# Optimization experiments

Measured on AMD Instinct MI355X. Metric: run time of the kernel, lower is better.

Reference implementation:

```python
"""Hybrid bidirectional encoder block (Hymba-style parallel head groups).

One layer:  h = RMSNorm(x);  [q|k|v|u] = h @ W_in  (one combined input projection)
  head group A (half the mixing width, 8 heads x 64): 2-D neighbourhood attention over the
      token grid (row = t // 64, col = t % 64), window min(8, ROWS) x 16 clamped inside the grid,
      per-head QK RMS-norm, learned per-head relative-position bias over the 2-D offset.
  head group B (other half, 4 channel groups x 128): multi-scale centred mean pooling
      (windows 2/4/8/16, cumulative-sum form, border windows average valid positions only)
      minus the token, per-group linear map, learned per-channel scale.
  x = x + concat(A, B) @ W_out;   x = x + SwiGLU(RMSNorm(x)).
Inputs: x (BATCH, SEQ, D_MODEL) float32 plus per-layer parameters stacked on a leading DEPTH axis.
Output: (BATCH, SEQ, D_MODEL).
"""
import jax, jax.numpy as jnp
from jax import lax

D_MODEL = 1024
BATCH = 16
SEQ = 4096
DEPTH = 1

GRID_W = 64
NA_WIDTH = D_MODEL // 2
NA_HEADS = 8
NA_HEAD_DIM = NA_WIDTH // NA_HEADS
WIN_ROWS_MAX = 8
WIN_COLS = 16
POOL_WIDTH = D_MODEL - NA_WIDTH
POOL_WINDOWS = (2, 4, 8, 16)
POOL_GROUPS = len(POOL_WINDOWS)
POOL_GROUP_DIM = POOL_WIDTH // POOL_GROUPS
MIX_WIDTH = NA_WIDTH + POOL_WIDTH
IN_WIDTH = 3 * NA_WIDTH + POOL_WIDTH
D_FF = -(-8 * D_MODEL // (3 * 256)) * 256
EPS = 1e-6


def rms_norm(x, g):
    xf = x.astype(jnp.float32)
    y = xf * lax.rsqrt(jnp.mean(xf * xf, axis=-1, keepdims=True) + EPS)
    return (y * g.astype(jnp.float32)).astype(x.dtype)


def neighbourhood_attention(q, k, v, rpb):
    B, T, H, Dh = q.shape
    rows = T // GRID_W
    wr = min(WIN_ROWS_MAX, rows)
    q = q.reshape(B, rows, GRID_W, H, Dh)
    k = k.reshape(B, rows, GRID_W, H, Dh)
    v = v.reshape(B, rows, GRID_W, H, Dh)
    row_start = jnp.clip(jnp.arange(rows) - wr // 2, 0, rows - wr)
    cols = jnp.arange(GRID_W)
    col_idx = jnp.clip(cols - WIN_COLS // 2, 0, GRID_W - WIN_COLS)[:, None] + jnp.arange(WIN_COLS)
    col_rel = col_idx - cols[:, None] + (WIN_COLS - 1)
    rpb_cols = rpb.astype(jnp.float32)[:, :, col_rel]
    scale = Dh ** -0.5

    def one_row(r):
        rs = row_start[r]
        kb = lax.dynamic_slice_in_dim(k, rs, wr, axis=1)
        vb = lax.dynamic_slice_in_dim(v, rs, wr, axis=1)
        kg = kb[:, :, col_idx]
        vg = vb[:, :, col_idx]
        qr = lax.dynamic_index_in_dim(q, r, axis=1, keepdims=False)
        row_rel = rs + jnp.arange(wr) - r + (WIN_ROWS_MAX - 1)
        bias = jnp.transpose(rpb_cols[:, row_rel], (0, 2, 1, 3))
        s = jnp.einsum('bqhd,bwqkhd->bhqwk', qr, kg,
                       preferred_element_type=jnp.float32) * scale + bias[None]
        p = jax.nn.softmax(s.reshape(B, H, GRID_W, wr * WIN_COLS), axis=-1)
        p = p.reshape(B, H, GRID_W, wr, WIN_COLS).astype(v.dtype)
        return jnp.einsum('bhqwk,bwqkhd->bqhd', p, vg)

    out = lax.map(one_row, jnp.arange(rows))
    return jnp.moveaxis(out, 0, 1).reshape(B, T, H * Dh)


def multiscale_pool(u, w_pool, pool_scale):
    B, T, C = u.shape
    uf = u.astype(jnp.float32)
    csum = jnp.concatenate([jnp.zeros((B, 1, C), jnp.float32), jnp.cumsum(uf, axis=1)], axis=1)
    t = jnp.arange(T)
    outs = []
    for g, w in enumerate(POOL_WINDOWS):
        sl = slice(g * POOL_GROUP_DIM, (g + 1) * POOL_GROUP_DIM)
        lo = jnp.clip(t - w // 2, 0, T)
        hi = jnp.clip(t + w // 2, 0, T)
        cg = csum[:, :, sl]
        mean = (cg[:, hi] - cg[:, lo]) / (hi - lo).astype(jnp.float32)[:, None]
        outs.append(mean - uf[:, :, sl])
    d = jnp.stack(outs, axis=2).astype(u.dtype)
    y = jnp.einsum('btgc,gcd->btgd', d, w_pool).reshape(B, T, C)
    return y * pool_scale


def setup_inputs(seed: int = 0) -> dict:
    key = jax.random.key(seed)
    ks = jax.random.split(key, 14)
    f32 = jnp.float32
    nrm = lambda k, shape, fan_in: jax.random.normal(k, shape, f32) * fan_in ** -0.5
    gain = lambda k, shape: 1.0 + 0.02 * jax.random.normal(k, shape, f32)
    return {
        "x": jax.random.normal(ks[0], (BATCH, SEQ, D_MODEL), f32),
        "norm1_g": gain(ks[1], (DEPTH, D_MODEL)),
        "w_in": nrm(ks[2], (DEPTH, D_MODEL, IN_WIDTH), D_MODEL),
        "q_norm_g": gain(ks[3], (DEPTH, NA_HEAD_DIM)),
        "k_norm_g": gain(ks[4], (DEPTH, NA_HEAD_DIM)),
        "rpb": 0.1 * jax.random.normal(ks[5], (DEPTH, NA_HEADS, 2 * WIN_ROWS_MAX - 1, 2 * WIN_COLS - 1), f32),
        "w_pool": nrm(ks[6], (DEPTH, POOL_GROUPS, POOL_GROUP_DIM, POOL_GROUP_DIM), POOL_GROUP_DIM),
        "pool_scale": gain(ks[7], (DEPTH, POOL_WIDTH)),
        "w_out": nrm(ks[8], (DEPTH, MIX_WIDTH, D_MODEL), MIX_WIDTH),
        "norm2_g": gain(ks[9], (DEPTH, D_MODEL)),
        "w_gate": nrm(ks[10], (DEPTH, D_MODEL, D_FF), D_MODEL),
        "w_up": nrm(ks[11], (DEPTH, D_MODEL, D_FF), D_MODEL),
        "w_down": nrm(ks[12], (DEPTH, D_FF, D_MODEL), D_FF),
    }


def reference(x, norm1_g, w_in, q_norm_g, k_norm_g, rpb, w_pool, pool_scale, w_out,
              norm2_g, w_gate, w_up, w_down):
    B, T, _ = x.shape
    for l in range(DEPTH):
        h = rms_norm(x, norm1_g[l])
        proj = h @ w_in[l]
        q = proj[..., :NA_WIDTH].reshape(B, T, NA_HEADS, NA_HEAD_DIM)
        k = proj[..., NA_WIDTH:2 * NA_WIDTH].reshape(B, T, NA_HEADS, NA_HEAD_DIM)
        v = proj[..., 2 * NA_WIDTH:3 * NA_WIDTH].reshape(B, T, NA_HEADS, NA_HEAD_DIM)
        u = proj[..., 3 * NA_WIDTH:]
        q = rms_norm(q, q_norm_g[l])
        k = rms_norm(k, k_norm_g[l])
        a = neighbourhood_attention(q, k, v, rpb[l])
        p = multiscale_pool(u, w_pool[l], pool_scale[l])
        x = x + jnp.concatenate([a, p], axis=-1) @ w_out[l]
        h2 = rms_norm(x, norm2_g[l])
        x = x + (jax.nn.silu(h2 @ w_gate[l]) * (h2 @ w_up[l])) @ w_down[l]
    return x
```

## Files before the change

kernel.hip:

```cpp
#include <hip/hip_runtime.h>
#include <cstdio>
#include <cstdint>

#define LAS __attribute__((address_space(3)))
#define GAS __attribute__((address_space(1)))
typedef unsigned short bf16_t;
typedef short bf16x8 __attribute__((ext_vector_type(8)));
typedef short s16x4 __attribute__((ext_vector_type(4)));
typedef float f32x4 __attribute__((ext_vector_type(4)));
typedef float f32x2 __attribute__((ext_vector_type(2)));
typedef unsigned u32x4 __attribute__((ext_vector_type(4)));
typedef unsigned u32x2 __attribute__((ext_vector_type(2)));

constexpr int BATCH = 16, SEQ = 4096, D = 1024, M = BATCH * SEQ;
constexpr int NA = 512, NHEAD = 8, HD = 64, NIN = 2048, FF = 2816, NGU = 2 * FF;
constexpr float EPS = 1e-6f;
constexpr float LOG2E = 1.4426950408889634f;

__device__ __forceinline__ unsigned cvt_pk_bf16(float lo, float hi) { unsigned r; asm volatile("v_cvt_pk_bf16_f32 %0, %1, %2" : "=v"(r) : "v"(lo), "v"(hi)); return r; }

namespace pg8 {
constexpr int BM = 256, BK = 64, HALF = 128, HTB = HALF * BK * 2, STAGE_BYTES = 8 * HTB, NXCD = 8, WGM = 8;

__host__ __device__ __forceinline__ int lds_byte(int r, int c) { const int st = (r >> 4) * 2 + (c >> 5), rr = r & 15, cc = c & 31, ob = rr * 64 + cc * 2; return st * 1024 + (ob ^ (((ob >> 9) & 1) << 5)); }
__host__ __device__ __forceinline__ void stage_rc(int b, int& R, int& C) { const int st = b / 1024, sb = b % 1024, swz = sb ^ (((sb >> 9) & 1) << 5); R = (st >> 1) * 16 + swz / 64; C = (st & 1) * 32 + (swz % 64) / 2; }
__host__ __device__ __forceinline__ int perm32(int rho) { const int n = rho >> 4, i = rho & 15; return 8 * (i >> 2) + 4 * n + (i & 3); }

struct Unit { int pm, pn; };
struct Gemm { const bf16_t* A; const bf16_t* Bt; int M, N, K; };

struct StaticOrder {
    int nM, nN, nwg, G, c;
    __host__ __device__ void init(int M_, int N_, int G_, int c_) { nM = M_ / BM; nN = N_ / BM; nwg = nM * nN; G = G_; c = c_; }
    __host__ __device__ bool next(int i, Unit& u) const {
        const long L = (long)i * G + c; if (L >= nwg) return false;
        int wgid = (int)L; { const int q = nwg / NXCD, r = nwg % NXCD, xcd = wgid % NXCD, off = wgid / NXCD; wgid = (xcd < r ? xcd * (q + 1) : r * (q + 1) + (xcd - r) * q) + off; }
        const int nig = WGM * nN, gid = wgid / nig, fm = gid * WGM, gsz = (nM - fm) < WGM ? (nM - fm) : WGM;
        u.pm = fm + ((wgid % nig) % gsz); u.pn = (wgid % nig) / gsz; return true;
    }
    __device__ __forceinline__ void a_ready(const Unit&) const {}
    __device__ __forceinline__ void done(const Unit&) const {}
};

struct RevOrder : StaticOrder {
    __host__ __device__ bool next(int i, Unit& u) const { const bool ok = StaticOrder::next(i, u); if (ok) u.pm = nM - 1 - u.pm; return ok; }
};


struct EpiIn {
    static constexpr bool PERM = true, AFTER_DRAIN = false;
// ... 25 lines not shown
            for (int i = 0; i < 8; ++i) ss[i] += __shfl_xor(ss[i], 32);
#pragma unroll
            for (int i = 0; i < 8; ++i) { const int ai = i >> 2, m = i & 3;
                bf16_t* rowp = base + (size_t)(ai * HALF + m * 16) * rstride;
                const float r = __builtin_amdgcn_rsqf(ss[i] * (1.0f / 64.0f) + EPS);
#pragma unroll
                for (int bj = 0; bj < 2; ++bj) {
                    const f32x4 v0 = acc[ai][bj][m][0] * r * gv[bj][0], v1 = acc[ai][bj][m][1] * r * gv[bj][1];
                    u32x4 w; w.x = cvt_pk_bf16(v0[0], v0[1]); w.y = cvt_pk_bf16(v0[2], v0[3]); w.z = cvt_pk_bf16(v1[0], v1[1]); w.w = cvt_pk_bf16(v1[2], v1[3]);
                    *(u32x4*)(rowp + bj * 32) = w; }
            }
        } else {
#pragma unroll
            for (int ai = 0; ai < 2; ++ai)
#pragma unroll
                for (int m = 0; m < 4; ++m) {
                    bf16_t* rowp = base + (size_t)(ai * HALF + m * 16) * rstride;
#pragma unroll
                    for (int bj = 0; bj < 2; ++bj) {
                        const f32x4 v0 = acc[ai][bj][m][0], v1 = acc[ai][bj][m][1];
                        u32x4 w; w.x = cvt_pk_bf16(v0[0], v0[1]); w.y = cvt_pk_bf16(v0[2], v0[3]); w.z = cvt_pk_bf16(v1[0], v1[1]); w.w = cvt_pk_bf16(v1[2], v1[3]);
                        *(u32x4*)(rowp + bj * 32) = w; }
                }
        }
    }
};

struct EpiOut {
    static constexpr bool PERM = true, AFTER_DRAIN = false;
    const bf16_t* XN; const float* rrow; const float* g1; bf16_t* XB; float* ss;
    __device__ __forceinline__ void operator()(const f32x4 (&acc)[2][2][4][2], const Unit& u, int wr, int wc, int fr, int fq) const {
        const int row0 = u.pm * BM + wr * 64 + fr, col0 = u.pn * BM + wc * 32 + 8 * fq;
        const size_t off0 = (size_t)row0 * D + col0;
        const bf16_t* __restrict__ xp = XN + off0; bf16_t* __restrict__ bp = XB + off0;
        f32x4 gi[2][2];
#pragma unroll
        for (int bj = 0; bj < 2; ++bj)
#pragma unroll
            for (int n = 0; n < 2; ++n) { const f32x4 gv = *(const f32x4*)(g1 + col0 + bj * HALF + 4 * n);
                gi[bj][n] = (f32x4){__builtin_amdgcn_rcpf(gv[0]), __builtin_amdgcn_rcpf(gv[1]), __builtin_amdgcn_rcpf(gv[2]), __builtin_amdgcn_rcpf(gv[3])}; }
        u32x4 xa[8][2]; float rr[8], part[8];
#pragma unroll
        for (int i = 0; i < 8; ++i) rr[i] = rrow[row0 + (i >> 2) * HALF + (i & 3) * 16];
#define EO_LOAD(i) do { const size_t o_ = (size_t)(((i) >> 2) * HALF + ((i) & 3) * 16) * D; xa[i][0] = *(const u32x4*)(xp + o_); xa[i][1] = *(const u32x4*)(xp + o_ + HALF); } while (0)
        EO_LOAD(0); EO_LOAD(1); EO_LOAD(2); EO_LOAD(3);
        asm volatile("" ::: "memory");
#pragma unroll
        for (int i = 0; i < 8; ++i) { const int ai = i >> 2, m = i & 3; const size_t o_ = (size_t)(ai * HALF + m * 16) * D; float p = 0.f;
#pragma unroll
            for (int bj = 0; bj < 2; ++bj) { const u32x4 w_ = xa[i][bj];
                const f32x4 x0 = {__builtin_bit_cast(float, w_.x << 16), __builtin_bit_cast(float, w_.x & 0xffff0000u), __builtin_bit_cast(float, w_.y << 16), __builtin_bit_cast(float, w_.y & 0xffff0000u)};
                const f32x4 x1 = {__builtin_bit_cast(float, w_.z << 16), __builtin_bit_cast(float, w_.z & 0xffff0000u), __builtin_bit_cast(float, w_.w << 16), __builtin_bit_cast(float, w_.w & 0xffff0000u)};
                const f32x4 v0 = acc[ai][bj][m][0] + x0 * (gi[bj][0] * rr[i]), v1 = acc[ai][bj][m][1] + x1 * (gi[bj][1] * rr[i]);
                u32x4 w; w.x = cvt_pk_bf16(v0[0], v0[1]); w.y = cvt_pk_bf16(v0[2], v0[3]); w.z = cvt_pk_bf16(v1[0], v1[1]); w.w = cvt_pk_bf16(v1[2], v1[3]);
                *(u32x4*)(bp + o_ + bj * HALF) = w;
                p += (v0[0] * v0[0] + v0[1] * v0[1]) + (v0[2] * v0[2] + v0[3] * v0[3]) + (v1[0] * v1[0] + v1[1] * v1[1]) + (v1[2] * v1[2] + v1[3] * v1[3]); }
            part[i] = p;
            if (i + 4 < 8) { EO_LOAD((i + 4) & 7); }
            asm volatile("" ::: "memory"); }
#undef EO_LOAD
#pragma unroll
        for (int i = 0; i < 8; ++i) part[i] += __shfl_xor(part[i], 16);
#pragma unroll
        for (int i = 0; i < 8; ++i) part[i] += __shfl_xor(part[i], 32);
        if (fq == 0) {
#pragma unroll
            for (int i = 0; i < 8; ++i) atomicAdd(ss + row0 + (i >> 2) * HALF + (i & 3) * 16, part[i]);
        }
    }
};

struct EpiGU {
    static constexpr bool PERM = true, AFTER_DRAIN = false;
    bf16_t* ACT; const float* ss;
    __device__ __forceinline__ void operator()(const f32x4 (&acc)[2][2][4][2], const Unit& u, int wr, int wc, int fr, int fq) const {
        const int row0 = u.pm * BM + wr * 64 + fr, col0 = u.pn * HALF + wc * 32 + 8 * fq;
        float sv[8];
#pragma unroll
        for (int i = 0; i < 8; ++i) sv[i] = ss[row0 + (i >> 2) * HALF + (i & 3) * 16];
        asm volatile("" ::: "memory");
#pragma unroll
        for (int i = 0; i < 8; ++i) { const int ai = i >> 2, m = i & 3;
            const float rstd = __builtin_amdgcn_rsqf(sv[i] * (1.0f / (float)D) + EPS), ne = -LOG2E * rstd, r2 = rstd * rstd;
            unsigned w[4];
#pragma unroll
            for (int n = 0; n < 2; ++n)
#pragma unroll
                for (int h = 0; h < 2; ++h) {
                    const f32x2 g = {acc[ai][0][m][n][2 * h], acc[ai][0][m][n][2 * h + 1]}, up = {acc[ai][1][m][n][2 * h], acc[ai][1][m][n][2 * h + 1]};
                    const f32x2 t = g * ne; f32x2 e; e.x = __builtin_amdgcn_exp2f(t.x); e.y = __builtin_amdgcn_exp2f(t.y);
                    const f32x2 d = e + 1.0f; f32x2 r; r.x = __builtin_amdgcn_rcpf(d.x); r.y = __builtin_amdgcn_rcpf(d.y);
                    const f32x2 a = (g * up) * (r * r2);
                    w[2 * n + h] = cvt_pk_bf16(a.x, a.y); }
            *(u32x4*)(ACT + (size_t)(row0 + ai * HALF + m * 16) * FF + col0) = (u32x4){w[0], w[1], w[2], w[3]};
        }
    }
};

struct EpiDown {
    static constexpr bool PERM = true, AFTER_DRAIN = false;
    const bf16_t* XB; float* out;
    __device__ __forceinline__ void operator()(const f32x4 (&acc)[2][2][4][2], const Unit& u, int wr, int wc, int fr, int fq) const {
        const int row0 = u.pm * BM + wr * 64 + fr, col0 = u.pn * BM + wc * 32 + 8 * fq;
        const size_t off0 = (size_t)row0 * D + col0;
        const bf16_t* __restrict__ bp = XB + off0; float* __restrict__ op = out + off0;
        u32x4 xa[8][2];
#define ED_LOAD(i) do { const size_t o_ = (size_t)(((i) >> 2) * HALF + ((i) & 3) * 16) * D; xa[i][0] = *(const u32x4*)(bp + o_); xa[i][1] = *(const u32x4*)(bp + o_ + HALF); } while (0)
        ED_LOAD(0); ED_LOAD(1); ED_LOAD(2); ED_LOAD(3);
        asm volatile("" ::: "memory");
#pragma unroll
        for (int i = 0; i < 8; ++i) { const int ai = i >> 2, m = i & 3; const size_t o_ = (size_t)(ai * HALF + m * 16) * D;
#pragma unroll
            for (int bj = 0; bj < 2; ++bj) { const u32x4 w = xa[i][bj];
                const f32x4 r0 = {__builtin_bit_cast(float, w.x << 16), __builtin_bit_cast(float, w.x & 0xffff0000u), __builtin_bit_cast(float, w.y << 16), __builtin_bit_cast(float, w.y & 0xffff0000u)};
                const f32x4 r1 = {__builtin_bit_cast(float, w.z << 16), __builtin_bit_cast(float, w.z & 0xffff0000u), __builtin_bit_cast(float, w.w << 16), __builtin_bit_cast(float, w.w & 0xffff0000u)};
                *(f32x4*)(op + o_ + bj * HALF) = acc[ai][bj][m][0] + r0; *(f32x4*)(op + o_ + bj * HALF + 4) = acc[ai][bj][m][1] + r1; }
            if (i + 4 < 8) { ED_LOAD((i + 4) & 7); }
            asm volatile("" ::: "memory"); }
#undef ED_LOAD
    }
};

template <class Epi, class Sched, bool ALIGN_EPI = false, bool SP2 = false>
__device__ __forceinline__ void gemm_phase(LAS unsigned char* lds, const Gemm g, const Sched& S, const Epi& E) {
    const int tid = threadIdx.x, wid = __builtin_amdgcn_readfirstlane(tid >> 6), lane = tid & 63, wr = wid >> 2, wc = wid & 3, fr = lane & 15, fq = lane >> 4;
    const int K = g.K, nt = K / BK;
    unsigned voffA[2], voffB[2];
#pragma unroll
    for (int i = 0; i < 2; ++i) { int R, C; stage_rc(tid * 16 + i * 8192, R, C); const int Rb = Epi::PERM ? ((R & ~31) + perm32(R & 31)) : R;
        voffA[i] = (unsigned)(R * K + C) * 2u; voffB[i] = (unsigned)(Rb * K + C) * 2u; }
    const size_t kstep = (size_t)(BK * 2);
    const size_t hstep = (size_t)HALF * K * 2;
    const size_t tstep = 2 * hstep;
    const unsigned ldsw = (unsigned)wid * 1024u;
    const int aoff = lds_byte(wr * 64 + fr, fq * 8), boff = lds_byte(wc * 32 + fr, fq * 8);
#define PG8_SA(b, h) (((b) * 2 + (h)) * HTB)
#define PG8_SB(b, h) ((4 + (b) * 2 + (h)) * HTB)
#define PG8_STAGE(bufoff, gbase, voff) do { _Pragma("unroll") for (int _i = 0; _i < 2; ++_i) \
        __builtin_amdgcn_global_load_lds((const unsigned*)((const char*)(gbase) + (voff)[_i]), (LAS unsigned*)(lds + (bufoff) + ldsw + _i * 8192), 16, 0, 0); } while (0)
#define PG8_LDA(dst, b, h) do { _Pragma("unroll") for (int m = 0; m < 4; ++m) _Pragma("unroll") for (int k = 0; k < 2; ++k) dst[m][k] = *(const LAS bf16x8*)(lds + PG8_SA(b, h) + aoff + m * 2048 + k * 1024); } while (0)
#define PG8_LDB(dst, b, h) do { _Pragma("unroll") for (int n = 0; n < 2; ++n) _Pragma("unroll") for (int k = 0; k < 2; ++k) dst[n][k] = *(const LAS bf16x8*)(lds + PG8_SB(b, h) + boff + n * 2048 + k * 1024); } while (0)
#define PG8_MMA(ai, bj, At, Bt) do { __builtin_amdgcn_s_setprio(1); _Pragma("unroll") for (int m = 0; m < 4; ++m) _Pragma("unroll") for (int n = 0; n < 2; ++n) _Pragma("unroll") for (int k = 0; k < 2; ++k) \
        acc[ai][bj][m][n] = __builtin_amdgcn_mfma_f32_16x16x32_bf16(Bt[n][k], At[m][k], acc[ai][bj][m][n], 0, 0, 0); __builtin_amdgcn_s_setprio(0); } while (0)
#define PG8_WAIT_V(n) asm volatile("s_waitcnt vmcnt(" #n ")" ::: "memory")
#define PG8_WAIT_L(n) asm volatile("s_waitcnt lgkmcnt(" #n ")" ::: "memory")
#define PG8_BAR __builtin_amdgcn_s_barrier()
#define PG8_SCHED __builtin_amdgcn_sched_barrier(0)
    Unit cur, nxt; int ui = 0;
    if (!S.next(0, cur)) return;
    f32x4 acc[2][2][4][2];
#pragma unroll
    for (int a = 0; a < 2; ++a)
#pragma unroll
        for (int b = 0; b < 2; ++b)
#pragma unroll
            for (int m = 0; m < 4; ++m)
#pragma unroll
                for (int n = 0; n < 2; ++n) acc[a][b][m][n] = (f32x4){0.f, 0.f, 0.f, 0.f};
    bf16x8 At[4][2], B0[2][2], B1[2][2];
    const char* cA = (const char*)g.A + (size_t)cur.pm * tstep; const char* cB = (const char*)g.Bt + (size_t)cur.pn * tstep;
    S.a_ready(cur);
    if constexpr (SP2) {
        PG8_STAGE(PG8_SB(0, 0), cB, voffB); PG8_STAGE(PG8_SB(0, 1), cB + hstep, voffB); PG8_STAGE(PG8_SA(0, 0), cA, voffA); PG8_STAGE(PG8_SA(0, 1), cA + hstep, voffA);
        if (wr == 1) PG8_BAR;
        PG8_WAIT_V(2); PG8_BAR;
        PG8_STAGE(PG8_SB(1, 0), cB + kstep, voffB); PG8_STAGE(PG8_SA(1, 0), cA + kstep, voffA); PG8_STAGE(PG8_SB(1, 1), cB + hstep + kstep, voffB);
        PG8_WAIT_V(6); PG8_BAR;
    } else {
        PG8_STAGE(PG8_SB(0, 0), cB, voffB); PG8_STAGE(PG8_SA(0, 0), cA, voffA); PG8_STAGE(PG8_SB(0, 1), cB + hstep, voffB); PG8_STAGE(PG8_SA(0, 1), cA + hstep, voffA);
        if (wr == 1) PG8_BAR;
        PG8_WAIT_V(4); PG8_BAR;
        PG8_STAGE(PG8_SB(1, 0), cB + kstep, voffB); PG8_STAGE(PG8_SA(1, 0), cA + kstep, voffA); PG8_STAGE(PG8_SB(1, 1), cB + hstep + kstep, voffB);
        PG8_WAIT_V(6); PG8_BAR;
    }
    for (;;) {
        const bool has_next = S.next(ui + 1, nxt);
        const char* nA = has_next ? (const char*)g.A + (size_t)nxt.pm * tstep : cA; const char* nB = has_next ? (const char*)g.Bt + (size_t)nxt.pn * tstep : cB;
        for (int t = 0; t < nt; t += 2) {
            const bool last = (t == nt - 2);
            const char* a1 = cA + (size_t)(t + 1) * kstep;
            const char* a2 = last ? nA : cA + (size_t)(t + 2) * kstep; const char* b2 = last ? nB : cB + (size_t)(t + 2) * kstep;
            const char* a3 = a2 + kstep; const char* b3 = b2 + kstep;
            if (last && has_next) S.a_ready(nxt);
            if constexpr (SP2) {
            PG8_LDB(B0, 0, 0); PG8_LDB(B1, 0, 1); PG8_SCHED; PG8_LDA(At, 0, 0); PG8_STAGE(PG8_SA(1, 1), a1 + hstep, voffA);
            PG8_WAIT_V(8); PG8_WAIT_L(0); PG8_BAR; PG8_MMA(0, 0, At, B0); PG8_MMA(0, 1, At, B1); PG8_BAR; PG8_SCHED;
            PG8_LDA(At, 0, 1); PG8_STAGE(PG8_SB(0, 0), b2, voffB); PG8_STAGE(PG8_SB(0, 1), b2 + hstep, voffB); PG8_STAGE(PG8_SA(0, 0), a2, voffA);
            PG8_WAIT_V(8); PG8_WAIT_L(0); PG8_BAR; PG8_MMA(1, 0, At, B0); PG8_MMA(1, 1, At, B1); PG8_BAR; PG8_SCHED;
            PG8_LDB(B0, 1, 0); PG8_LDB(B1, 1, 1); PG8_SCHED; PG8_LDA(At, 1, 0); PG8_STAGE(PG8_SA(0, 1), a2 + hstep, voffA);
            PG8_WAIT_V(8); PG8_WAIT_L(0); PG8_BAR; PG8_MMA(0, 0, At, B0); PG8_MMA(0, 1, At, B1); PG8_BAR; PG8_SCHED;
            PG8_LDA(At, 1, 1); PG8_STAGE(PG8_SB(1, 0), b3, voffB); PG8_STAGE(PG8_SB(1, 1), b3 + hstep, voffB); PG8_STAGE(PG8_SA(1, 0), a3, voffA);
            PG8_WAIT_V(8); PG8_WAIT_L(0); PG8_BAR; PG8_MMA(1, 0, At, B0); PG8_MMA(1, 1, At, B1); PG8_BAR; PG8_SCHED;
            } else {
            PG8_LDB(B0, 0, 0); PG8_SCHED; PG8_LDA(At, 0, 0); PG8_STAGE(PG8_SA(1, 1), a1 + hstep, voffA);
            PG8_WAIT_L(8); PG8_BAR; PG8_WAIT_L(0); PG8_MMA(0, 0, At, B0); PG8_BAR; PG8_SCHED;
            PG8_LDB(B1, 0, 1); PG8_STAGE(PG8_SB(0, 0), b2, voffB);
            PG8_BAR; PG8_WAIT_L(0); PG8_MMA(0, 1, At, B1); PG8_BAR;
            PG8_LDA(At, 0, 1); PG8_STAGE(PG8_SA(0, 0), a2, voffA);
            PG8_BAR; PG8_WAIT_L(0); PG8_MMA(1, 0, At, B0); PG8_BAR; PG8_SCHED;
            PG8_STAGE(PG8_SB(0, 1), b2 + hstep, voffB);
            PG8_WAIT_V(6); PG8_BAR; PG8_MMA(1, 1, At, B1); PG8_BAR;
            PG8_LDB(B0, 1, 0); PG8_SCHED; PG8_LDA(At, 1, 0); PG8_STAGE(PG8_SA(0, 1), a2 + hstep, voffA);
            PG8_WAIT_L(8); PG8_BAR; PG8_WAIT_L(0); PG8_MMA(0, 0, At, B0); PG8_BAR; PG8_SCHED;
            PG8_LDB(B1, 1, 1); PG8_STAGE(PG8_SB(1, 0), b3, voffB);
            PG8_BAR; PG8_WAIT_L(0); PG8_MMA(0, 1, At, B1); PG8_BAR;
            PG8_LDA(At, 1, 1); PG8_STAGE(PG8_SA(1, 0), a3, voffA);
            PG8_BAR; PG8_WAIT_L(0); PG8_MMA(1, 0, At, B0); PG8_BAR; PG8_SCHED;
            PG8_STAGE(PG8_SB(1, 1), b3 + hstep, voffB);
            PG8_WAIT_V(6); PG8_BAR; PG8_MMA(1, 1, At, B1); PG8_BAR;
            }
        }
        if constexpr (ALIGN_EPI) { if (wr == 0) PG8_BAR; }
        if constexpr (!Epi::AFTER_DRAIN) { E(acc, cur, wr, wc, fr, fq); S.done(cur); }
        if (!has_next) break;
#pragma unroll
// ... 121 lines not shown
            XB_SPIN(xb_ld(&bar[XB_XGEN(b.x)]) == gen, bar);
            __builtin_amdgcn_fence(__ATOMIC_ACQUIRE, "agent");
            asm volatile("s_waitcnt vmcnt(0)" ::: "memory");
        }
    }
    __syncthreads();
}

struct Frame {
    LAS unsigned char* lds;
    volatile LAS unsigned* MISC;
    gu32* ctl;
    int tid, lane, wave;
    int vcu, G;
    const float *x, *g1, *w_in, *gq, *gk, *rpb, *w_pool, *pscale, *w_out, *g2, *w_gate, *w_up, *w_down;
    float* out;
    bf16_t *Win_t, *Wout_t, *Wgu_t, *Wdn_t;
    bf16_t *XN, *QKVZ, *XB, *ACT;
    float* ss; float* rrow; bf16_t* MIX;
};

__device__ __forceinline__ float wave_sum(float v) {
#pragma unroll
    for (int o = 1; o < 64; o <<= 1) v += __shfl_xor(v, o);
    return v;
}

__device__ __forceinline__ void p0_tile_out(bf16_t* WT, int K, int drow0, int k0, LAS float* scr, int lane) {
    LDS_WAIT(); asm volatile("" ::: "memory");
    const int c = lane & 7;
#pragma unroll
    for (int j = 0; j < 4; ++j) { const int n = (lane >> 3) + 8 * j; const LAS float* s = scr + (8 * c) * 33 + n;
        u32x4 o; o.x = pk2(s[0 * 33], s[1 * 33]); o.y = pk2(s[2 * 33], s[3 * 33]); o.z = pk2(s[4 * 33], s[5 * 33]); o.w = pk2(s[6 * 33], s[7 * 33]);
        *(GAS u32x4*)(WT + (size_t)(drow0 + n) * K + k0 + 8 * c) = o; }
    LDS_WAIT(); asm volatile("" ::: "memory");
}
__device__ __forceinline__ void p0_transpose_item(const float* W, int ldw, int K, int k0, int n0, const float* gkv, bf16_t* WT, int drow0, LAS float* scr, int lane) {
#pragma unroll
    for (int i = 0; i < 32; ++i) { const int kk = 2 * i + (lane >> 5); float v = W[(size_t)(k0 + kk) * ldw + n0 + (lane & 31)]; if (gkv) v *= gkv[k0 + kk]; scr[kk * 33 + (lane & 31)] = v; }
    p0_tile_out(WT, K, drow0, k0, scr, lane);
}
__device__ __forceinline__ void p0_fold_item(const float* w_in, const float* w_pool, const float* pscale, int k0, int n0z, bf16_t* WT, int drow0, int lane) {
    const int n = lane & 31, kh = lane >> 5, g = n0z >> 7, d = (n0z & 127) + n;
    float acc[4] = {0.f, 0.f, 0.f, 0.f};
    const float* wrow = w_in + (size_t)(k0 + 4 * kh) * NIN + 3 * NA + 128 * g;
    const float* wp = w_pool + (size_t)g * 128 * 128 + d;
#pragma unroll 8
    for (int c4 = 0; c4 < 32; ++c4) {
        const float p0 = wp[(4 * c4 + 0) * 128], p1 = wp[(4 * c4 + 1) * 128], p2 = wp[(4 * c4 + 2) * 128], p3 = wp[(4 * c4 + 3) * 128];
#pragma unroll
        for (int i = 0; i < 4; ++i) { const f32x4 w = *(const f32x4*)(wrow + (size_t)i * NIN + 4 * c4); acc[i] += (w[0] * p0 + w[1] * p1) + (w[2] * p2 + w[3] * p3); }
    }
    const float ps = pscale[n0z + n];
    float hi[4];
#pragma unroll
    for (int i = 0; i < 4; ++i) { acc[i] *= ps; hi[i] = __shfl(acc[i], (lane + 32) & 63); }
    if (lane < 32) { u32x4 o; o.x = pk2(acc[0], acc[1]); o.y = pk2(acc[2], acc[3]); o.z = pk2(hi[0], hi[1]); o.w = pk2(hi[2], hi[3]);
        *(GAS u32x4*)(WT + (size_t)(drow0 + n) * D + k0) = o; }
}
__device__ __forceinline__ int win_drow(int n0) { const int pn = n0 >> 8, c = n0 & 255; return 256 * pn + 128 * ((c >> 5) & 1) + 32 * (c >> 6); }

template <int R> __device__ __forceinline__ void rms_rows(const float* x, const f32x4 (&gg)[4], bf16_t* XN, float* rrow, int m0, int lane) {
    f32x4 v[R][4]; float s[R];
#pragma unroll
    for (int r = 0; r < R; ++r) { const GAS f32x4* xr = (const GAS f32x4*)(x + (size_t)(m0 + r) * D) + lane;
#pragma unroll
        for (int j = 0; j < 4; ++j) v[r][j] = xr[64 * j]; }
#pragma unroll
    for (int r = 0; r < R; ++r) { float a = 0.f;
#pragma unroll
        for (int j = 0; j < 4; ++j) a += (v[r][j].x * v[r][j].x + v[r][j].y * v[r][j].y) + (v[r][j].z * v[r][j].z + v[r][j].w * v[r][j].w);
        s[r] = a; }
#pragma unroll
    for (int o = 1; o < 64; o <<= 1) {
#pragma unroll
        for (int r = 0; r < R; ++r) s[r] += __shfl_xor(s[r], o); }
#pragma unroll
    for (int r = 0; r < R; ++r) { const float ms = s[r] * (1.f / D) + EPS, rstd = __builtin_amdgcn_rsqf(ms);
        if (lane == 0) rrow[m0 + r] = ms * rstd;
        GAS unsigned long long* o8 = (GAS unsigned long long*)(XN + (size_t)(m0 + r) * D) + lane;
#pragma unroll
        for (int j = 0; j < 4; ++j) o8[64 * j] = (unsigned long long)pk2(v[r][j].x * rstd * gg[j].x, v[r][j].y * rstd * gg[j].y) | ((unsigned long long)pk2(v[r][j].z * rstd * gg[j].z, v[r][j].w * rstd * gg[j].w) << 32); }
}

struct P0Item { const float* W; const float* gk; bf16_t* WT; int ldw, K, k0, n0, drow0; };
__device__ __forceinline__ void p0_prologue(Frame& F) {
    LAS float* scr = (LAS float*)(F.lds + RING_OFF + F.wave * 16384);
    const int gw = F.vcu * NWAVES + F.wave, NGW = F.G * NWAVES, lane = F.lane;
    constexpr int KB = D / 64;
    constexpr int I_QKV = KB * (3 * NA / 32), I_O = KB * (D / 32), I_G = KB * (FF / 32), I_DN = (FF / 64) * (D / 32);
    constexpr int NITEMS = I_QKV + I_O + 2 * I_G + I_DN;
    for (int it = gw; it < (D / 8) * (NA / 32); it += NGW) { const int nb = it & 15, kb = it >> 4; p0_fold_item(F.w_in, F.w_pool, F.pscale, 8 * kb, 32 * nb, F.Win_t, win_drow(3 * NA + 32 * nb), lane); }
    f32x4 gg[4];
#pragma unroll
    for (int j = 0; j < 4; ++j) gg[j] = *((const f32x4*)F.g1 + lane + 64 * j);
    const int RPW = (M + F.G - 1) / F.G, rbeg = F.vcu * RPW, rend = (rbeg + RPW) < M ? (rbeg + RPW) : M, nb8 = (rend - rbeg) / 8;
    volatile LAS unsigned* tick = F.MISC + 16;
    int it = gw; bool rows_left = true;
    while (it < NITEMS || rows_left) {
        const bool has_item = it < NITEMS; P0Item I{};
        if (has_item) {
            int r = it;
            if (r < I_QKV) { const int nb = r % (3 * NA / 32), kb = r / (3 * NA / 32); I = P0Item{F.w_in, nullptr, F.Win_t, NIN, D, 64 * kb, 32 * nb, win_drow(32 * nb)}; }
            else if ((r -= I_QKV) < I_O) { const int nb = r % (D / 32), kb = r / (D / 32); I = P0Item{F.w_out, nullptr, F.Wout_t, D, D, 64 * kb, 32 * nb, 32 * nb}; }
            else if ((r -= I_O) < 2 * I_G) { const int up = r >= I_G; if (up) r -= I_G; const int nb = r % (FF / 32), kb = r / (FF / 32), n0 = 32 * nb;
                I = P0Item{up ? F.w_up : F.w_gate, F.g2, F.Wgu_t, FF, D, 64 * kb, n0, 256 * (n0 >> 7) + (n0 & 127) + 128 * up}; }
            else { r -= 2 * I_G; const int nb = r % (D / 32), kb = r / (D / 32); I = P0Item{F.w_down, nullptr, F.Wdn_t, D, FF, 64 * kb, 32 * nb, 32 * nb}; }
        }
        float wv[32];
        if (has_item) {
#pragma unroll
            for (int i = 0; i < 32; ++i) { const int kk = 2 * i + (lane >> 5); wv[i] = I.W[(size_t)(I.k0 + kk) * I.ldw + I.n0 + (lane & 31)]; }
        }
        int m0 = 0;
        if (rows_left) { unsigned t = 0; if (lane == 0) t = __hip_atomic_fetch_add((LAS unsigned*)tick, 1u, __ATOMIC_RELAXED, __HIP_MEMORY_SCOPE_WORKGROUP);
            t = __builtin_amdgcn_readfirstlane(t); rows_left = (int)t < nb8; m0 = rbeg + 8 * (int)t; }
        f32x4 v[8][4];
        if (rows_left) {
#pragma unroll
            for (int r = 0; r < 8; ++r) { const GAS f32x4* xr = (const GAS f32x4*)(F.x + (size_t)(m0 + r) * D) + lane;
#pragma unroll
                for (int j = 0; j < 4; ++j) v[r][j] = xr[64 * j]; }
        }
        if (has_item) {
            if (I.gk) {
#pragma unroll
                for (int i = 0; i < 32; ++i) wv[i] *= I.gk[I.k0 + 2 * i + (lane >> 5)];
            }
#pragma unroll
            for (int i = 0; i < 32; ++i) scr[(2 * i + (lane >> 5)) * 33 + (lane & 31)] = wv[i];
            p0_tile_out(I.WT, I.K, I.drow0, I.k0, scr, lane);
        }
        if (rows_left) {
            float s[8];
#pragma unroll
            for (int r = 0; r < 8; ++r) { float a = 0.f;
#pragma unroll
                for (int j = 0; j < 4; ++j) a += (v[r][j].x * v[r][j].x + v[r][j].y * v[r][j].y) + (v[r][j].z * v[r][j].z + v[r][j].w * v[r][j].w);
                s[r] = a; }
#pragma unroll
            for (int o = 1; o < 64; o <<= 1) {
#pragma unroll
                for (int r = 0; r < 8; ++r) s[r] += __shfl_xor(s[r], o); }
#pragma unroll
            for (int r = 0; r < 8; ++r) { const float ms = s[r] * (1.f / D) + EPS, rstd = __builtin_amdgcn_rsqf(ms);
                if (lane == 0) F.rrow[m0 + r] = ms * rstd;
                GAS unsigned long long* o8 = (GAS unsigned long long*)(F.XN + (size_t)(m0 + r) * D) + lane;
#pragma unroll
                for (int j = 0; j < 4; ++j) o8[64 * j] = (unsigned long long)pk2(v[r][j].x * rstd * gg[j].x, v[r][j].y * rstd * gg[j].y) | ((unsigned long long)pk2(v[r][j].z * rstd * gg[j].z, v[r][j].w * rstd * gg[j].w) << 32); }
        }
        it += NGW;
    }
    if (F.wave == 0) for (int m = rbeg + 8 * nb8; m < rend; ++m) rms_rows<1>(F.x, gg, F.XN, F.rrow, m, lane);
}

constexpr int AT_IMG = 15 * 40 * 128;
constexpr int AT_A = 0;
constexpr int AT_B = AT_IMG;
constexpr int AT_TAB = 2 * AT_IMG;
static_assert(AT_TAB + 15 * 64 * 4 <= LDSCTL_OFF, "attention LDS map");
__device__ __forceinline__ int rs_of(int r) { int v = r - 4; v = v < 0 ? 0 : v; return v > 56 ? 56 : v; }

struct AttnUnit { int b, h, jh, r0, krow_lo, nrows; };
__device__ __forceinline__ AttnUnit attn_decode(int un) {
    AttnUnit u; const int bh = un >> 4, rc = (un >> 1) & 7; u.jh = un & 1; u.b = bh >> 3; u.h = bh & 7;
    u.r0 = 8 * rc; u.krow_lo = rs_of(u.r0); u.nrows = rs_of(u.r0 + 7) + 8 - u.krow_lo;
    return u;
}
__device__ __forceinline__ void glds16(const void* gsrc, unsigned lds_dst) { unsigned keep;
    asm volatile("s_mov_b32 %0, m0\n\ts_mov_b32 m0, %2\n\ts_nop 0\n\tglobal_load_lds_dwordx4 %1, off\n\ts_mov_b32 m0, %0" : "=&s"(keep) : "v"(gsrc), "s"(lds_dst) : "memory"); }
#define ATT_WAIT_BAR() do { asm volatile("s_waitcnt vmcnt(0) lgkmcnt(0)" ::: "memory"); __builtin_amdgcn_s_barrier(); asm volatile("" ::: "memory"); } while (0)
template <int KIND> __device__ __forceinline__ void attn_dma(unsigned dst, const bf16_t* src, const AttnUnit& u, int wid, int lane) {
    const int np = u.nrows * 5;
    const char* base = (const char*)(src + ((size_t)(u.b * NHEAD + u.h) * SEQ + u.krow_lo * 64 + 24 * u.jh) * HD);
#pragma unroll
    for (int it = 0; it < 10; ++it) {
        const int pi = it * 8 + wid;
        if (pi < np) {
            const int w = (pi * 205) >> 10, p = pi - 5 * w, c = 8 * p + (lane >> 3);
            const int sw = (KIND == 0) ? (((c >> 1) & 1) | (((c >> 3) & 3) << 1)) : ((((c >> 1) & 1) << 1) | (((c >> 3) & 1) << 2));
            const int ch = (lane & 7) ^ sw;
            const char* gp = base + (w * 64 + c) * (HD * 2) + ch * 16;
// ... 78 lines not shown
#pragma unroll
            for (int jb = 0; jb < 2; ++jb) { nq[jb][0] = qf[jb][0]; nq[jb][1] = qf[jb][1]; }
            if (ui < UW - 1) {
                un = attn_decode(uidx + ui + 1);
                attn_dma<0>(lds0 + AT_A, Kg, un, wid, lane);
#pragma unroll
                for (int jb = 0; jb < 2; ++jb) { const bf16_t* qp = Qg + ((size_t)(un.b * NHEAD + un.h) * SEQ + (un.r0 + wid) * 64 + 32 * un.jh + 16 * jb + q) * HD + 8 * g; nq[jb][0] = *(const bf16x8*)qp; nq[jb][1] = *(const bf16x8*)(qp + 32); }
            }
#pragma unroll
            for (int jb = 0; jb < 2; ++jb) {
                const int o = 8 * jb, cq = 32 * u.jh + 16 * jb + q;
                f32x4 ov[4];
#pragma unroll
                for (int n = 0; n < 4; ++n) ov[n] = (f32x4){0.f, 0.f, 0.f, 0.f};
                {
                    const int qr = q >> 2, p = lane & 3;
                    const int fv = (((qr >> 1) & 1) << 1) | (((jb + g) & 1) << 2);
                    const LAS unsigned char* vb = lds + AT_B + (wbase * 40 + o + 8 * g + qr) * 128 + (p >> 1) * 16 + (p & 1) * 8;
                    const LAS unsigned char* vn[4];
#pragma unroll
                    for (int n = 0; n < 4; ++n) vn[n] = vb + ((2 * n) ^ fv) * 16;
#pragma unroll
                    for (int wl = 0; wl < 8; ++wl) {
                        const bf16x8 pf = __builtin_bit_cast(bf16x8, pw[jb][wl]);
#pragma unroll
                        for (int n = 0; n < 4; ++n) {
                            const s16x4 lo = __builtin_bit_cast(s16x4, __builtin_amdgcn_ds_read_tr16_b64_v4i16((LAS s16x4*)(vn[n] + wl * 5120)));
                            const s16x4 hi = __builtin_bit_cast(s16x4, __builtin_amdgcn_ds_read_tr16_b64_v4i16((LAS s16x4*)(vn[n] + wl * 5120 + 512)));
                            const bf16x8 vf = (bf16x8){lo[0], lo[1], lo[2], lo[3], hi[0], hi[1], hi[2], hi[3]};
                            ov[n] = __builtin_amdgcn_mfma_f32_16x16x32_bf16(vf, pf, ov[n], 0, 0, 0);
                        }
                    }
                }
                bf16_t* op = MIX + ((size_t)(u.b * SEQ + r * 64 + cq)) * D + u.h * HD + 4 * g;
#pragma unroll
                for (int n = 0; n < 4; ++n) { u32x2 w; w.x = cvt_pk_bf16(ov[n][0] * il[jb], ov[n][1] * il[jb]); w.y = cvt_pk_bf16(ov[n][2] * il[jb], ov[n][3] * il[jb]); *(u32x2*)(op + 16 * n) = w; }
            }
            ATT_WAIT_BAR();
            u = un;
#pragma unroll
            for (int jb = 0; jb < 2; ++jb) { qf[jb][0] = nq[jb][0]; qf[jb][1] = nq[jb][1]; }
        }
    }
}

__device__ __forceinline__ void up8(const u32x4 w, float (&v)[8]) {
    v[0] = bflo(w.x); v[1] = bfhi(w.x); v[2] = bflo(w.y); v[3] = bfhi(w.y); v[4] = bflo(w.z); v[5] = bfhi(w.z); v[6] = bflo(w.w); v[7] = bfhi(w.w);
}
__device__ __forceinline__ void pool_run(const bf16_t* __restrict__ Zg, bf16_t* __restrict__ MIX, int gw, int lane) {
    const int tb = 32 * gw, b = tb >> 12, t0 = tb & (SEQ - 1);
    const int half = 1 << (lane >> 4);
    const bf16_t* zb = Zg + (size_t)(b * SEQ) * NA + 8 * lane;
    bf16_t* ob = MIX + (size_t)(b * SEQ) * D + NA + 8 * lane;
    float S[8];
#pragma unroll
    for (int e = 0; e < 8; ++e) S[e] = 0.f;
    {   u32x4 w[16];
#pragma unroll
        for (int d = 0; d < 16; ++d) { int i = t0 + d - 8; i = i < 0 ? 0 : i; i = i > SEQ - 1 ? SEQ - 1 : i; w[d] = *(const u32x4*)(zb + (size_t)i * NA); }
#pragma unroll
        for (int d = 0; d < 16; ++d) { const int dd = d - 8, i = t0 + dd; const float mk = (dd >= -half && dd < half && i >= 0 && i < SEQ) ? 1.f : 0.f; float v[8]; up8(w[d], v);
#pragma unroll
            for (int e = 0; e < 8; ++e) S[e] += mk * v[e]; } }
    for (int c = 0; c < 4; ++c) {
        u32x4 zt[8], za[8], zs[8];
#pragma unroll
        for (int k = 0; k < 8; ++k) { const int t = t0 + 8 * c + k; int ia = t + half, is = t - half; ia = ia > SEQ - 1 ? SEQ - 1 : ia; is = is < 0 ? 0 : is;
            zt[k] = *(const u32x4*)(zb + (size_t)t * NA); za[k] = *(const u32x4*)(zb + (size_t)ia * NA); zs[k] = *(const u32x4*)(zb + (size_t)is * NA); }
#pragma unroll
        for (int k = 0; k < 8; ++k) { const int t = t0 + 8 * c + k;
            const int lo = (t - half) < 0 ? 0 : (t - half), hi = (t + half) > SEQ ? SEQ : (t + half);
            const float inv = 1.0f / (float)(hi - lo);
            float v[8]; up8(zt[k], v);
            u32x4 w;
            w.x = cvt_pk_bf16(S[0] * inv - v[0], S[1] * inv - v[1]); w.y = cvt_pk_bf16(S[2] * inv - v[2], S[3] * inv - v[3]);
            w.z = cvt_pk_bf16(S[4] * inv - v[4], S[5] * inv - v[5]); w.w = cvt_pk_bf16(S[6] * inv - v[6], S[7] * inv - v[7]);
            *(u32x4*)(ob + (size_t)t * D) = w;
            const float ma = (t + half < SEQ) ? 1.f : 0.f, ms = (t - half >= 0) ? 1.f : 0.f;
            float a[8], s[8]; up8(za[k], a); up8(zs[k], s);
#pragma unroll
            for (int e = 0; e < 8; ++e) S[e] += ma * a[e] - ms * s[e]; }
    }
}

__device__ __forceinline__ void p2_mixer(Frame& F) {
    const bf16_t* Qg = F.QKVZ; const bf16_t* Kg = F.QKVZ + (size_t)M * NA; const bf16_t* Vg = F.QKVZ + 2 * (size_t)M * NA; const bf16_t* Zg = F.QKVZ + 3 * (size_t)M * NA;
    bf16_t* MIX = F.MIX;
    for (int gw = F.vcu * NWAVES + F.wave; gw < M / 32; gw += F.G * NWAVES) pool_run(Zg, MIX, gw, F.lane);
    p2_attention(F, Qg, Kg, Vg, MIX);
    __syncthreads();
}

struct Args { const float* in[13]; float* out; unsigned char* ws; int ph_lo, ph_hi, li, pad; };
__global__ void __launch_bounds__(NWAVES * 64, 2) fwd_megakernel(Args args) {
    extern __shared__ __attribute__((aligned(16))) unsigned char lds[];
    Frame F;
    F.lds = (LAS unsigned char*)lds;
    F.MISC = (volatile LAS unsigned*)(F.lds + MISC_OFF);
    F.tid = threadIdx.x; F.lane = F.tid & 63; F.wave = __builtin_amdgcn_readfirstlane(F.tid >> 6);
    F.G = gridDim.x; { const int bx = blockIdx.x; F.vcu = (F.G % 8 == 0) ? (bx % 8) * (F.G / 8) + bx / 8 : bx; }
    unsigned char* ws = args.ws;
    F.ctl = (gu32*)(ws + WS_CTL);
    F.x = args.in[0]; F.g1 = args.in[1]; F.w_in = args.in[2]; F.gq = args.in[3]; F.gk = args.in[4]; F.rpb = args.in[5]; F.w_pool = args.in[6];
    F.pscale = args.in[7]; F.w_out = args.in[8]; F.g2 = args.in[9]; F.w_gate = args.in[10]; F.w_up = args.in[11]; F.w_down = args.in[12]; F.out = args.out;
    F.Win_t = (bf16_t*)(ws + WS_WIN); F.Wout_t = (bf16_t*)(ws + WS_WOUT); F.Wgu_t = (bf16_t*)(ws + WS_WGU); F.Wdn_t = (bf16_t*)(ws + WS_WDN);
    F.XN = (bf16_t*)(ws + WS_XN); F.QKVZ = (bf16_t*)(ws + WS_QKVZ); F.XB = (bf16_t*)(ws + WS_XB); F.ACT = (bf16_t*)(ws + WS_ACT);
    F.ss = (float*)(ws + WS_CTL) + CW_SS; F.rrow = (float*)(ws + WS_CTL) + CW_SS + M; F.MIX = (bf16_t*)(ws + WS_ACT);
    for (int u = F.tid; u < (LDS_BYTES - LDSCTL_OFF) / 4; u += NWAVES * 64) ((LAS unsigned*)(F.lds + LDSCTL_OFF))[u] = 0u;
    __syncthreads();
    XcdBarrier bar; bar.bar = (unsigned*)(F.ctl + CW_BAR); bar.x = 0; bar.st = nullptr;
// ... 69 lines not shown
```

Baseline: 1.502 ms.

## Store GEMM operands in 16x32 tiled layout so each staged K-block is contiguous

Adds a tiled address function that groups each 16-row by 32-column bf16 block into a contiguous 1 KB chunk. It switches the normalized activations, the mixer output, the SwiGLU activations, the residual buffer and the transposed weights to this layout, so the GEMM loaders read contiguous 2 KB K-steps instead of strided rows. This is meant to cut the number of cache lines and DRAM pages touched per stage load. The cost is scattered small writes in producers such as the pool and attention stores, and every producer and consumer must agree on the layout, which risks correctness if one is missed. The Z buffer the pool reads stays row-major through a non-tiled A path, since A_TILED is a template parameter.

```diff
diff --git a/kernel.hip b/kernel.hip
--- a/kernel.hip
+++ b/kernel.hip
@@ -16,6 +16,8 @@
 constexpr int NA = 512, NHEAD = 8, HD = 64, NIN = 2048, FF = 2816, NGU = 2 * FF;
 constexpr float EPS = 1e-6f;
 constexpr float LOG2E = 1.4426950408889634f;
+
+__host__ __device__ __forceinline__ size_t tl_off(int row, int k, int K) { return ((((size_t)(row >> 4) * (size_t)(K >> 5)) + (size_t)(k >> 5)) << 9) + (size_t)((row & 15) * 32 + (k & 31)); }
 
 __device__ __forceinline__ unsigned cvt_pk_bf16(float lo, float hi) { unsigned r; asm volatile("v_cvt_pk_bf16_f32 %0, %1, %2" : "=v"(r) : "v"(lo), "v"(hi)); return r; }
 
@@ -107,7 +109,7 @@
     __device__ __forceinline__ void operator()(const f32x4 (&acc)[2][2][4][2], const Unit& u, int wr, int wc, int fr, int fq) const {
         const int row0 = u.pm * BM + wr * 64 + fr, col0 = u.pn * BM + wc * 32 + 8 * fq;
         const size_t off0 = (size_t)row0 * D + col0;
-        const bf16_t* __restrict__ xp = XN + off0; bf16_t* __restrict__ bp = XB + off0;
+        const bf16_t* __restrict__ xp = XN + tl_off(row0, col0, D); bf16_t* __restrict__ bp = XB + tl_off(row0, col0, D);
         f32x4 gi[2][2];
 #pragma unroll
         for (int bj = 0; bj < 2; ++bj)
@@ -117,7 +119,7 @@
         u32x4 xa[8][2]; float rr[8], part[8];
 #pragma unroll
         for (int i = 0; i < 8; ++i) rr[i] = rrow[row0 + (i >> 2) * HALF + (i & 3) * 16];
-#define EO_LOAD(i) do { const size_t o_ = (size_t)(((i) >> 2) * HALF + ((i) & 3) * 16) * D; xa[i][0] = *(const u32x4*)(xp + o_); xa[i][1] = *(const u32x4*)(xp + o_ + HALF); } while (0)
+#define EO_LOAD(i) do { const size_t o_ = (size_t)((((i) >> 2) * 8 + ((i) & 3)) * (D / 32)) * 512; xa[i][0] = *(const u32x4*)(xp + o_); xa[i][1] = *(const u32x4*)(xp + o_ + 4 * 512); } while (0)
         EO_LOAD(0); EO_LOAD(1); EO_LOAD(2); EO_LOAD(3);
         asm volatile("" ::: "memory");
 #pragma unroll
@@ -128,7 +130,7 @@
                 const f32x4 x1 = {__builtin_bit_cast(float, w_.z << 16), __builtin_bit_cast(float, w_.z & 0xffff0000u), __builtin_bit_cast(float, w_.w << 16), __builtin_bit_cast(float, w_.w & 0xffff0000u)};
                 const f32x4 v0 = acc[ai][bj][m][0] + x0 * (gi[bj][0] * rr[i]), v1 = acc[ai][bj][m][1] + x1 * (gi[bj][1] * rr[i]);
                 u32x4 w; w.x = cvt_pk_bf16(v0[0], v0[1]); w.y = cvt_pk_bf16(v0[2], v0[3]); w.z = cvt_pk_bf16(v1[0], v1[1]); w.w = cvt_pk_bf16(v1[2], v1[3]);
-                *(u32x4*)(bp + o_ + bj * HALF) = w;
+                *(u32x4*)(bp + (size_t)((ai * 8 + m) * (D / 32) + 4 * bj) * 512) = w;
                 p += (v0[0] * v0[0] + v0[1] * v0[1]) + (v0[2] * v0[2] + v0[3] * v0[3]) + (v1[0] * v1[0] + v1[1] * v1[1]) + (v1[2] * v1[2] + v1[3] * v1[3]); }
             part[i] = p;
             if (i + 4 < 8) { EO_LOAD((i + 4) & 7); }
@@ -167,7 +169,7 @@
                     const f32x2 d = e + 1.0f; f32x2 r; r.x = __builtin_amdgcn_rcpf(d.x); r.y = __builtin_amdgcn_rcpf(d.y);
                     const f32x2 a = (g * up) * (r * r2);
                     w[2 * n + h] = cvt_pk_bf16(a.x, a.y); }
-            *(u32x4*)(ACT + (size_t)(row0 + ai * HALF + m * 16) * FF + col0) = (u32x4){w[0], w[1], w[2], w[3]};
+            *(u32x4*)(ACT + tl_off(row0 + ai * HALF + m * 16, col0, FF)) = (u32x4){w[0], w[1], w[2], w[3]};
         }
     }
 };
@@ -178,9 +180,9 @@
     __device__ __forceinline__ void operator()(const f32x4 (&acc)[2][2][4][2], const Unit& u, int wr, int wc, int fr, int fq) const {
         const int row0 = u.pm * BM + wr * 64 + fr, col0 = u.pn * BM + wc * 32 + 8 * fq;
         const size_t off0 = (size_t)row0 * D + col0;
-        const bf16_t* __restrict__ bp = XB + off0; float* __restrict__ op = out + off0;
+        const bf16_t* __restrict__ bp = XB + tl_off(row0, col0, D); float* __restrict__ op = out + off0;
         u32x4 xa[8][2];
-#define ED_LOAD(i) do { const size_t o_ = (size_t)(((i) >> 2) * HALF + ((i) & 3) * 16) * D; xa[i][0] = *(const u32x4*)(bp + o_); xa[i][1] = *(const u32x4*)(bp + o_ + HALF); } while (0)
+#define ED_LOAD(i) do { const size_t o_ = (size_t)((((i) >> 2) * 8 + ((i) & 3)) * (D / 32)) * 512; xa[i][0] = *(const u32x4*)(bp + o_); xa[i][1] = *(const u32x4*)(bp + o_ + 4 * 512); } while (0)
         ED_LOAD(0); ED_LOAD(1); ED_LOAD(2); ED_LOAD(3);
         asm volatile("" ::: "memory");
 #pragma unroll
@@ -196,15 +198,15 @@
     }
 };
 
-template <class Epi, class Sched, bool ALIGN_EPI = false, bool SP2 = false>
+template <class Epi, class Sched, bool ALIGN_EPI = false, bool SP2 = false, bool A_TILED = true>
 __device__ __forceinline__ void gemm_phase(LAS unsigned char* lds, const Gemm g, const Sched& S, const Epi& E) {
     const int tid = threadIdx.x, wid = __builtin_amdgcn_readfirstlane(tid >> 6), lane = tid & 63, wr = wid >> 2, wc = wid & 3, fr = lane & 15, fq = lane >> 4;
     const int K = g.K, nt = K / BK;
     unsigned voffA[2], voffB[2];
 #pragma unroll
     for (int i = 0; i < 2; ++i) { int R, C; stage_rc(tid * 16 + i * 8192, R, C); const int Rb = Epi::PERM ? ((R & ~31) + perm32(R & 31)) : R;
-        voffA[i] = (unsigned)(R * K + C) * 2u; voffB[i] = (unsigned)(Rb * K + C) * 2u; }
-    const size_t kstep = (size_t)(BK * 2);
+        voffA[i] = A_TILED ? (unsigned)tl_off(R, C, K) * 2u : (unsigned)(R * K + C) * 2u; voffB[i] = (unsigned)tl_off(Rb, C, K) * 2u; }
+    const size_t kstepA = A_TILED ? (size_t)2048 : (size_t)(BK * 2), kstepB = 2048;
     const size_t hstep = (size_t)HALF * K * 2;
     const size_t tstep = 2 * hstep;
     const unsigned ldsw = (unsigned)wid * 1024u;
@@ -239,13 +241,13 @@
         PG8_STAGE(PG8_SB(0, 0), cB, voffB); PG8_STAGE(PG8_SB(0, 1), cB + hstep, voffB); PG8_STAGE(PG8_SA(0, 0), cA, voffA); PG8_STAGE(PG8_SA(0, 1), cA + hstep, voffA);
         if (wr == 1) PG8_BAR;
         PG8_WAIT_V(2); PG8_BAR;
-        PG8_STAGE(PG8_SB(1, 0), cB + kstep, voffB); PG8_STAGE(PG8_SA(1, 0), cA + kstep, voffA); PG8_STAGE(PG8_SB(1, 1), cB + hstep + kstep, voffB);
+        PG8_STAGE(PG8_SB(1, 0), cB + kstepB, voffB); PG8_STAGE(PG8_SA(1, 0), cA + kstepA, voffA); PG8_STAGE(PG8_SB(1, 1), cB + hstep + kstepB, voffB);
         PG8_WAIT_V(6); PG8_BAR;
     } else {
         PG8_STAGE(PG8_SB(0, 0), cB, voffB); PG8_STAGE(PG8_SA(0, 0), cA, voffA); PG8_STAGE(PG8_SB(0, 1), cB + hstep, voffB); PG8_STAGE(PG8_SA(0, 1), cA + hstep, voffA);
         if (wr == 1) PG8_BAR;
         PG8_WAIT_V(4); PG8_BAR;
-        PG8_STAGE(PG8_SB(1, 0), cB + kstep, voffB); PG8_STAGE(PG8_SA(1, 0), cA + kstep, voffA); PG8_STAGE(PG8_SB(1, 1), cB + hstep + kstep, voffB);
+        PG8_STAGE(PG8_SB(1, 0), cB + kstepB, voffB); PG8_STAGE(PG8_SA(1, 0), cA + kstepA, voffA); PG8_STAGE(PG8_SB(1, 1), cB + hstep + kstepB, voffB);
         PG8_WAIT_V(6); PG8_BAR;
     }
     for (;;) {
@@ -253,9 +255,9 @@
         const char* nA = has_next ? (const char*)g.A + (size_t)nxt.pm * tstep : cA; const char* nB = has_next ? (const char*)g.Bt + (size_t)nxt.pn * tstep : cB;
         for (int t = 0; t < nt; t += 2) {
             const bool last = (t == nt - 2);
-            const char* a1 = cA + (size_t)(t + 1) * kstep;
-            const char* a2 = last ? nA : cA + (size_t)(t + 2) * kstep; const char* b2 = last ? nB : cB + (size_t)(t + 2) * kstep;
-            const char* a3 = a2 + kstep; const char* b3 = b2 + kstep;
+            const char* a1 = cA + (size_t)(t + 1) * kstepA;
+            const char* a2 = last ? nA : cA + (size_t)(t + 2) * kstepA; const char* b2 = last ? nB : cB + (size_t)(t + 2) * kstepB;
+            const char* a3 = a2 + kstepA; const char* b3 = b2 + kstepB;
             if (last && has_next) S.a_ready(nxt);
             if constexpr (SP2) {
             PG8_LDB(B0, 0, 0); PG8_LDB(B1, 0, 1); PG8_SCHED; PG8_LDA(At, 0, 0); PG8_STAGE(PG8_SA(1, 1), a1 + hstep, voffA);
@@ -443,7 +445,7 @@
 #pragma unroll
     for (int j = 0; j < 4; ++j) { const int n = (lane >> 3) + 8 * j; const LAS float* s = scr + (8 * c) * 33 + n;
         u32x4 o; o.x = pk2(s[0 * 33], s[1 * 33]); o.y = pk2(s[2 * 33], s[3 * 33]); o.z = pk2(s[4 * 33], s[5 * 33]); o.w = pk2(s[6 * 33], s[7 * 33]);
-        *(GAS u32x4*)(WT + (size_t)(drow0 + n) * K + k0 + 8 * c) = o; }
+        *(GAS u32x4*)(WT + tl_off(drow0 + n, k0 + 8 * c, K)) = o; }
     LDS_WAIT(); asm volatile("" ::: "memory");
 }
 __device__ __forceinline__ void p0_transpose_item(const float* W, int ldw, int K, int k0, int n0, const float* gkv, bf16_t* WT, int drow0, LAS float* scr, int lane) {
@@ -467,7 +469,7 @@
 #pragma unroll
     for (int i = 0; i < 4; ++i) { acc[i] *= ps; hi[i] = __shfl(acc[i], (lane + 32) & 63); }
     if (lane < 32) { u32x4 o; o.x = pk2(acc[0], acc[1]); o.y = pk2(acc[2], acc[3]); o.z = pk2(hi[0], hi[1]); o.w = pk2(hi[2], hi[3]);
-        *(GAS u32x4*)(WT + (size_t)(drow0 + n) * D + k0) = o; }
+        *(GAS u32x4*)(WT + tl_off(drow0 + n, k0, D)) = o; }
 }
 __device__ __forceinline__ int win_drow(int n0) { const int pn = n0 >> 8, c = n0 & 255; return 256 * pn + 128 * ((c >> 5) & 1) + 32 * (c >> 6); }
 
@@ -489,9 +491,9 @@
 #pragma unroll
     for (int r = 0; r < R; ++r) { const float ms = s[r] * (1.f / D) + EPS, rstd = __builtin_amdgcn_rsqf(ms);
         if (lane == 0) rrow[m0 + r] = ms * rstd;
-        GAS unsigned long long* o8 = (GAS unsigned long long*)(XN + (size_t)(m0 + r) * D) + lane;
-#pragma unroll
-        for (int j = 0; j < 4; ++j) o8[64 * j] = (unsigned long long)pk2(v[r][j].x * rstd * gg[j].x, v[r][j].y * rstd * gg[j].y) | ((unsigned long long)pk2(v[r][j].z * rstd * gg[j].z, v[r][j].w * rstd * gg[j].w) << 32); }
+        bf16_t* orow = XN + tl_off(m0 + r, 4 * lane, D);
+#pragma unroll
+        for (int j = 0; j < 4; ++j) *(GAS unsigned long long*)(orow + (size_t)j * 8 * 512) = (unsigned long long)pk2(v[r][j].x * rstd * gg[j].x, v[r][j].y * rstd * gg[j].y) | ((unsigned long long)pk2(v[r][j].z * rstd * gg[j].z, v[r][j].w * rstd * gg[j].w) << 32); }
 }
 
 struct P0Item { const float* W; const float* gk; bf16_t* WT; int ldw, K, k0, n0, drow0; };
@@ -556,9 +558,9 @@
 #pragma unroll
             for (int r = 0; r < 8; ++r) { const float ms = s[r] * (1.f / D) + EPS, rstd = __builtin_amdgcn_rsqf(ms);
                 if (lane == 0) F.rrow[m0 + r] = ms * rstd;
-                GAS unsigned long long* o8 = (GAS unsigned long long*)(F.XN + (size_t)(m0 + r) * D) + lane;
-#pragma unroll
-                for (int j = 0; j < 4; ++j) o8[64 * j] = (unsigned long long)pk2(v[r][j].x * rstd * gg[j].x, v[r][j].y * rstd * gg[j].y) | ((unsigned long long)pk2(v[r][j].z * rstd * gg[j].z, v[r][j].w * rstd * gg[j].w) << 32); }
+                bf16_t* orow = F.XN + tl_off(m0 + r, 4 * lane, D);
+#pragma unroll
+                for (int j = 0; j < 4; ++j) *(GAS unsigned long long*)(orow + (size_t)j * 8 * 512) = (unsigned long long)pk2(v[r][j].x * rstd * gg[j].x, v[r][j].y * rstd * gg[j].y) | ((unsigned long long)pk2(v[r][j].z * rstd * gg[j].z, v[r][j].w * rstd * gg[j].w) << 32); }
         }
         it += NGW;
     }
@@ -703,9 +705,9 @@
                         }
                     }
                 }
-                bf16_t* op = MIX + ((size_t)(u.b * SEQ + r * 64 + cq)) * D + u.h * HD + 4 * g;
-#pragma unroll
-                for (int n = 0; n < 4; ++n) { u32x2 w; w.x = cvt_pk_bf16(ov[n][0] * il[jb], ov[n][1] * il[jb]); w.y = cvt_pk_bf16(ov[n][2] * il[jb], ov[n][3] * il[jb]); *(u32x2*)(op + 16 * n) = w; }
+                bf16_t* op = MIX + tl_off(u.b * SEQ + r * 64 + cq, u.h * HD + 4 * g, D);
+#pragma unroll
+                for (int n = 0; n < 4; ++n) { u32x2 w; w.x = cvt_pk_bf16(ov[n][0] * il[jb], ov[n][1] * il[jb]); w.y = cvt_pk_bf16(ov[n][2] * il[jb], ov[n][3] * il[jb]); *(u32x2*)(op + (n >> 1) * 512 + (n & 1) * 16) = w; }
             }
             ATT_WAIT_BAR();
             u = un;
@@ -722,7 +724,7 @@
     const int tb = 32 * gw, b = tb >> 12, t0 = tb & (SEQ - 1);
     const int half = 1 << (lane >> 4);
     const bf16_t* zb = Zg + (size_t)(b * SEQ) * NA + 8 * lane;
-    bf16_t* ob = MIX + (size_t)(b * SEQ) * D + NA + 8 * lane;
+    bf16_t* ob = MIX + tl_off(b * SEQ, NA + 8 * lane, D);
     float S[8];
 #pragma unroll
     for (int e = 0; e < 8; ++e) S[e] = 0.f;
@@ -746,7 +748,7 @@
             u32x4 w;
             w.x = cvt_pk_bf16(S[0] * inv - v[0], S[1] * inv - v[1]); w.y = cvt_pk_bf16(S[2] * inv - v[2], S[3] * inv - v[3]);
             w.z = cvt_pk_bf16(S[4] * inv - v[4], S[5] * inv - v[5]); w.w = cvt_pk_bf16(S[6] * inv - v[6], S[7] * inv - v[7]);
-            *(u32x4*)(ob + (size_t)t * D) = w;
+            *(u32x4*)(ob + (size_t)(t >> 4) * (D / 32) * 512 + (t & 15) * 32) = w;
             const float ma = (t + half < SEQ) ? 1.f : 0.f, ms = (t - half >= 0) ? 1.f : 0.f;
             float a[8], s[8]; up8(za[k], a); up8(zs[k], s);
 #pragma unroll
```

After: 1.461 ms. -2.7%, faster.
